# Optimization experiments

Measured on AMD Instinct MI355X. Metric: run time of the kernel, lower is better.

## Reference

```python
import jax
import jax.numpy as jnp
from jax import lax

D_MODEL = 1024
BATCH = 2
SEQ = 16384
DEPTH = 2

GRID_W = 64
CTX_LEN = 256
Q_BLOCK = 128
WINDOW = 128
ROPE_BASE = 10000.0
EPS = 1e-6
NEG_INF = -1e30

MLA_HEADS = 8
MLA_NOPE = 64
MLA_ROPE = 32
MLA_V = 64
MLA_Q_RANK = 256
MLA_KV_RANK = 256

GQA_HEADS = 8
GQA_KV_HEADS = 2
GQA_DIM = 64

WIN_HEADS = 8
WIN_KV_HEADS = 2
WIN_DIM = 64

CONV_CH = 512
CONV_K = 3

AB_MIX = MLA_HEADS * MLA_V + GQA_HEADS * GQA_DIM
AB_SPLIT = (MLA_Q_RANK, MLA_KV_RANK, MLA_ROPE,
            GQA_HEADS * GQA_DIM, GQA_KV_HEADS * GQA_DIM, GQA_KV_HEADS * GQA_DIM,
            AB_MIX)
AB_IN = sum(AB_SPLIT)
CD_MIX = WIN_HEADS * WIN_DIM + CONV_CH
CD_SPLIT = (WIN_HEADS * WIN_DIM, WIN_KV_HEADS * WIN_DIM, WIN_KV_HEADS * WIN_DIM,
            CONV_CH, CONV_CH, CONV_CH, CD_MIX)
CD_IN = sum(CD_SPLIT)


def rmsnorm(x, gain=None):
    xf = x.astype(jnp.float32)
    y = xf * lax.rsqrt(jnp.mean(xf * xf, axis=-1, keepdims=True) + EPS)
    if gain is not None:
        y = y * gain.astype(jnp.float32)
    return y.astype(x.dtype)


def adaln(x, mod):
    shift, scale, gate = jnp.split(mod, 3, axis=-1)
    return rmsnorm(x) * (1.0 + scale) + shift, gate


def split_cols(t, sizes):
    out, off = [], 0
    for n in sizes:
        out.append(t[..., off:off + n])
        off += n
    return out


def grid_positions(n):
    rows = n // GRID_W
    row = jnp.repeat(jnp.arange(rows, dtype=jnp.float32), GRID_W)
    col = jnp.tile(jnp.arange(GRID_W, dtype=jnp.float32), rows)
    return row, col


def rope_1d(x, pos):
    half = x.shape[-1] // 2
    inv = ROPE_BASE ** (-jnp.arange(half, dtype=jnp.float32) / half)
    ang = pos[:, None] * inv[None, :]
    cos = jnp.cos(ang)[:, None, :].astype(x.dtype)
    sin = jnp.sin(ang)[:, None, :].astype(x.dtype)
    x1, x2 = x[..., :half], x[..., half:]
    return jnp.concatenate([x1 * cos - x2 * sin, x2 * cos + x1 * sin], axis=-1)


def axial_rope(x, row, col):
    half = x.shape[-1] // 2
    return jnp.concatenate([rope_1d(x[..., :half], row), rope_1d(x[..., half:], col)], axis=-1)


def rope_tail(x, rot_dim, row, col):
    return jnp.concatenate([x[..., :-rot_dim], axial_rope(x[..., -rot_dim:], row, col)], axis=-1)


def ctx_attention(q, k, v, sink=None):
    b, l, h, d = q.shape
    hk = k.shape[2]
    g = h // hk
    qg = q.reshape(b, l, hk, g, d)
    s = jnp.einsum('bqkgd,bnkd->bkgqn', qg, k, preferred_element_type=jnp.float32) * (d ** -0.5)
    if sink is not None:
        sk = jnp.broadcast_to(sink.reshape(hk, g).astype(jnp.float32)[None, :, :, None, None], (b, hk, g, l, 1))
        p = jax.nn.softmax(jnp.concatenate([s, sk], axis=-1), axis=-1)[..., :l]
    else:
        p = jax.nn.softmax(s, axis=-1)
    o = jnp.einsum('bkgqn,bnkd->bqkgd', p.astype(v.dtype), v)
    return o.reshape(b, l, h, v.shape[-1])


def joint_dense_attention(q, k, v, kc, vc):
    b, s, h, d = q.shape
    hk = k.shape[2]
    g = h // hk
    nb = s // Q_BLOCK
    kk = jnp.concatenate([kc, k], axis=1)
    vv = jnp.concatenate([vc, v], axis=1)
    qb = jnp.moveaxis(q.reshape(b, nb, Q_BLOCK, hk, g, d), 1, 0)

    def block(qi):
        sc = jnp.einsum('bqkgd,bnkd->bkgqn', qi, kk, preferred_element_type=jnp.float32) * (d ** -0.5)
        p = jax.nn.softmax(sc, axis=-1)
        return jnp.einsum('bkgqn,bnkd->bqkgd', p.astype(vv.dtype), vv)

    o = lax.map(block, qb)
    return jnp.moveaxis(o, 0, 1).reshape(b, s, h, v.shape[-1])


def joint_window_attention(q, k, v, kc, vc, sink):
    b, s, h, d = q.shape
    hk = k.shape[2]
    g = h // hk
    nb = s // Q_BLOCK
    l = kc.shape[1]
    pad = ((0, 0), (Q_BLOCK, Q_BLOCK), (0, 0), (0, 0))
    kp, vp = jnp.pad(k, pad), jnp.pad(v, pad)

    def bands(t):
        return jnp.concatenate(
            [t[:, j * Q_BLOCK: j * Q_BLOCK + s].reshape(b, nb, Q_BLOCK, hk, t.shape[-1]) for j in range(3)], axis=2)

    kb = jnp.moveaxis(bands(kp), 1, 0)
    vb = jnp.moveaxis(bands(vp), 1, 0)
    qb = jnp.moveaxis(q.reshape(b, nb, Q_BLOCK, hk, g, d), 1, 0)
    blk = jnp.arange(nb)[:, None, None] * Q_BLOCK
    qpos = blk + jnp.arange(Q_BLOCK)[None, :, None]
    kpos = blk - Q_BLOCK + jnp.arange(3 * Q_BLOCK)[None, None, :]
    mask = (jnp.abs(qpos - kpos) <= WINDOW) & (kpos >= 0) & (kpos < s)
    sink_l = sink.reshape(hk, g).astype(jnp.float32)
    scale = d ** -0.5

    def block(args):
        qi, ki, vi, mi = args
        s_loc = jnp.einsum('bqkgd,bmkd->bkgqm', qi, ki, preferred_element_type=jnp.float32) * scale
        s_loc = jnp.where(mi[None, None, None], s_loc, NEG_INF)
        s_ctx = jnp.einsum('bqkgd,blkd->bkgql', qi, kc, preferred_element_type=jnp.float32) * scale
        s_snk = jnp.broadcast_to(sink_l[None, :, :, None, None], (b, hk, g, Q_BLOCK, 1))
        p = jax.nn.softmax(jnp.concatenate([s_ctx, s_loc, s_snk], axis=-1), axis=-1)
        return (jnp.einsum('bkgql,blkd->bqkgd', p[..., :l].astype(vc.dtype), vc)
                + jnp.einsum('bkgqm,bmkd->bqkgd', p[..., l:l + 3 * Q_BLOCK].astype(vi.dtype), vi))

    o = lax.map(block, (qb, kb, vb, mask))
    return jnp.moveaxis(o, 0, 1).reshape(b, s, h, v.shape[-1])


def short_conv(u, w):
    ch = u.shape[-1]
    return lax.conv_general_dilated(u, w[:, None, :].astype(u.dtype), window_strides=(1,),
                                    padding=((CONV_K // 2, CONV_K // 2),),
                                    dimension_numbers=('NWC', 'WIO', 'NWC'), feature_group_count=ch)


def heads_ab(pp, cq_gain, ckv_gain, w_uq, w_ukv, q_gain, k_gain, qg_gain, kg_gain):
    cq, ckv, kr, gq, gk, gv, gate = split_cols(pp, AB_SPLIT)
    lead = pp.shape[:-1]
    qa = (rmsnorm(cq, cq_gain) @ w_uq).reshape(lead + (MLA_HEADS, MLA_NOPE + MLA_ROPE))
    kv = (rmsnorm(ckv, ckv_gain) @ w_ukv).reshape(lead + (MLA_HEADS, MLA_NOPE + MLA_V))
    kr_h = jnp.broadcast_to(kr[..., None, :], lead + (MLA_HEADS, MLA_ROPE))
    ka = jnp.concatenate([kv[..., :MLA_NOPE], kr_h], axis=-1)
    va = kv[..., MLA_NOPE:]
    qb = rmsnorm(gq.reshape(lead + (GQA_HEADS, GQA_DIM)), qg_gain)
    kb = rmsnorm(gk.reshape(lead + (GQA_KV_HEADS, GQA_DIM)), kg_gain)
    vb = gv.reshape(lead + (GQA_KV_HEADS, GQA_DIM))
    return rmsnorm(qa, q_gain), rmsnorm(ka, k_gain), va, qb, kb, vb, gate


def ab_layer(x, xc, mod, mod_c, w_in, w_out, cq_gain, ckv_gain, w_uq, w_ukv, q_gain, k_gain,
             qg_gain, kg_gain, row, col, update_ctx):
    b, s, _ = x.shape
    h, gate = adaln(x, mod)
    hc, gate_c = adaln(xc, mod_c)
    wts = (cq_gain, ckv_gain, w_uq, w_ukv, q_gain, k_gain, qg_gain, kg_gain)
    qa, ka, va, qb, kb, vb, g = heads_ab(h @ w_in, *wts)
    qac, kac, vac, qbc, kbc, vbc, gc = heads_ab(hc @ w_in, *wts)
    qa, ka = rope_tail(qa, MLA_ROPE, row, col), rope_tail(ka, MLA_ROPE, row, col)
    qb, kb = axial_rope(qb, row, col), axial_rope(kb, row, col)
    oa = joint_dense_attention(qa, ka, va, kac, vac).reshape(b, s, -1)
    ob = joint_dense_attention(qb, kb, vb, kbc, vbc).reshape(b, s, -1)
    mix = jnp.concatenate([oa, ob], axis=-1) * jax.nn.silu(g)
    x = x + gate * (mix @ w_out)
    if update_ctx:
        l = xc.shape[1]
        oac = ctx_attention(qac, kac, vac).reshape(b, l, -1)
        obc = ctx_attention(qbc, kbc, vbc).reshape(b, l, -1)
        mixc = jnp.concatenate([oac, obc], axis=-1) * jax.nn.silu(gc)
        xc = xc + gate_c * (mixc @ w_out)
    return x, xc


def heads_cd(pp, q_gain, k_gain):
    pq, pk, pv, gb, gcc, gh, gate = split_cols(pp, CD_SPLIT)
    lead = pp.shape[:-1]
    q = rmsnorm(pq.reshape(lead + (WIN_HEADS, WIN_DIM)), q_gain)
    k = rmsnorm(pk.reshape(lead + (WIN_KV_HEADS, WIN_DIM)), k_gain)
    v = pv.reshape(lead + (WIN_KV_HEADS, WIN_DIM))
    return q, k, v, gb, gcc, gh, gate


def cd_layer(x, xc, mod, mod_c, w_in, w_out, q_gain, k_gain, sink, conv_w, row, col, update_ctx):
    b, s, _ = x.shape
    h, gate = adaln(x, mod)
    hc, gate_c = adaln(xc, mod_c)
    q, k, v, gb, gcv, gh, g = heads_cd(h @ w_in, q_gain, k_gain)
    qc, kc, vc, gbc, gcvc, ghc, gc = heads_cd(hc @ w_in, q_gain, k_gain)
    q, k = axial_rope(q, row, col), axial_rope(k, row, col)
    oc = joint_window_attention(q, k, v, kc, vc, sink).reshape(b, s, -1)
    od = gb * short_conv(gcv * gh, conv_w)
    mix = jnp.concatenate([oc, od], axis=-1) * jax.nn.silu(g)
    x = x + gate * (mix @ w_out)
    if update_ctx:
        l = xc.shape[1]
        occ = ctx_attention(qc, kc, vc, sink).reshape(b, l, -1)
        odc = gbc * short_conv(gcvc * ghc, conv_w)
        mixc = jnp.concatenate([occ, odc], axis=-1) * jax.nn.silu(gc)
        xc = xc + gate_c * (mixc @ w_out)
    return x, xc


def setup_inputs(seed: int = 0) -> dict:
    key = jax.random.key(seed)
    ks = iter(jax.random.split(key, 32))
    f32 = jnp.float32
    n_ab = (DEPTH + 1) // 2
    n_cd = DEPTH // 2

    def nrm(shape, scale):
        return jax.random.normal(next(ks), shape, f32) * scale

    def gain(shape):
        return 1.0 + 0.1 * jax.random.normal(next(ks), shape, f32)

    return {
        'x': nrm((BATCH, SEQ, D_MODEL), 1.0),
        'c': nrm((BATCH, D_MODEL), 1.0),
        'ctx': nrm((BATCH, CTX_LEN, D_MODEL), 1.0),
        'c_ctx': nrm((D_MODEL,), 1.0),
        'mod_w': nrm((DEPTH, D_MODEL, 3 * D_MODEL), D_MODEL ** -0.5),
        'mod_b': nrm((DEPTH, 3 * D_MODEL), 0.02),
        'ab_w_in': nrm((n_ab, D_MODEL, AB_IN), D_MODEL ** -0.5),
        'ab_w_out': nrm((n_ab, AB_MIX, D_MODEL), AB_MIX ** -0.5),
        'mla_cq_gain': gain((n_ab, MLA_Q_RANK)),
        'mla_ckv_gain': gain((n_ab, MLA_KV_RANK)),
        'mla_w_uq': nrm((n_ab, MLA_Q_RANK, MLA_HEADS * (MLA_NOPE + MLA_ROPE)), MLA_Q_RANK ** -0.5),
        'mla_w_ukv': nrm((n_ab, MLA_KV_RANK, MLA_HEADS * (MLA_NOPE + MLA_V)), MLA_KV_RANK ** -0.5),
        'mla_q_gain': gain((n_ab, MLA_NOPE + MLA_ROPE)),
        'mla_k_gain': gain((n_ab, MLA_NOPE + MLA_ROPE)),
        'gqa_q_gain': gain((n_ab, GQA_DIM)),
        'gqa_k_gain': gain((n_ab, GQA_DIM)),
        'cd_w_in': nrm((n_cd, D_MODEL, CD_IN), D_MODEL ** -0.5),
        'cd_w_out': nrm((n_cd, CD_MIX, D_MODEL), CD_MIX ** -0.5),
        'win_q_gain': gain((n_cd, WIN_DIM)),
        'win_k_gain': gain((n_cd, WIN_DIM)),
        'win_sink': nrm((n_cd, WIN_HEADS), 0.5),
        'conv_w': nrm((n_cd, CONV_K, CONV_CH), CONV_K ** -0.5),
    }


def reference(x, c, ctx, c_ctx, mod_w, mod_b, ab_w_in, ab_w_out, mla_cq_gain, mla_ckv_gain,
              mla_w_uq, mla_w_ukv, mla_q_gain, mla_k_gain, gqa_q_gain, gqa_k_gain,
              cd_w_in, cd_w_out, win_q_gain, win_k_gain, win_sink, conv_w):
    n = x.shape[1]
    row, col = grid_positions(n)
    sc = jax.nn.silu(c)
    scc = jax.nn.silu(c_ctx)
    xc = ctx
# ... rest of the reference not shown
```

## Files before the change

### kernel.hip

```cpp
#include <hip/hip_runtime.h>
#include <hip/hip_cooperative_groups.h>
#include <cstdio>
#include <cstdint>
namespace cg = cooperative_groups;

typedef unsigned short u16;
using bf16x8 = __attribute__((ext_vector_type(8))) short;
using s16x4  = __attribute__((ext_vector_type(4))) short;
using f32x16 = __attribute__((ext_vector_type(16))) float;
using u32x4  = __attribute__((ext_vector_type(4))) unsigned;
using u32x2  = __attribute__((ext_vector_type(2))) unsigned;

constexpr int NB = 2, SEQ = 16384, DM = 1024, CL = 256;
constexpr int NLAT = NB * SEQ;
constexpr int NROW = NLAT + NB * CL;
constexpr int KVLEN = CL + SEQ;
constexpr int KV2LEN = KVLEN + 128;
constexpr int LD_AB = 2432, LD_CD = 3328;
constexpr float EPS = 1e-6f;
constexpr float QS_A = 0.14724461f;
constexpr float QS_B = 0.18033688f;
constexpr float LOG2E = 1.4426950408889634f;

constexpr size_t OFF_MODV      = 0;
// ... 375 lines not shown
    for (int k = 0; k < 2; ++k) rope_cs(pos, invM[k], !isctx, cM[k], sM[k]);
    const u16* pp = PP + (size_t)r * LD_AB;
    const u32x2 wq = *(const u32x2*)(pp + lane * 4), wk = *(const u32x2*)(pp + 256 + lane * 4);
    float s1 = bflo(wq[0]) * bflo(wq[0]) + bfhi(wq[0]) * bfhi(wq[0]) + bflo(wq[1]) * bflo(wq[1]) + bfhi(wq[1]) * bfhi(wq[1]);
    float s2 = bflo(wk[0]) * bflo(wk[0]) + bfhi(wk[0]) * bfhi(wk[0]) + bflo(wk[1]) * bflo(wk[1]) + bfhi(wk[1]) * bfhi(wk[1]);
    s1 = wave_sum(s1); s2 = wave_sum(s2);
    const float rstd_cq = rsqrtf(s1 * (1.f / 256) + EPS), rstd_ckv = rsqrtf(s2 * (1.f / 256) + EPS);
    { const u16* qa = QAR + (size_t)r * 768 + h * 96;
      const u32x4 nv = *(const u32x4*)(qa + 8 * t); const unsigned w1 = *(const unsigned*)(qa + 64 + rb), w2 = *(const unsigned*)(qa + 64 + rb + 8);
      float n[8] = {bflo(nv[0]) * rstd_cq, bfhi(nv[0]) * rstd_cq, bflo(nv[1]) * rstd_cq, bfhi(nv[1]) * rstd_cq, bflo(nv[2]) * rstd_cq, bfhi(nv[2]) * rstd_cq, bflo(nv[3]) * rstd_cq, bfhi(nv[3]) * rstd_cq};
      u16* dq = isctx ? QCA + ((size_t)(b * 8 + h) * CL + s) * 96 : QA + ((size_t)(b * 8 + h) * SEQ + s) * 96;
      head96(n, bflo(w1) * rstd_cq, bfhi(w1) * rstd_cq, bflo(w2) * rstd_cq, bfhi(w2) * rstd_cq, dq, t, rb, qgn, qgr, cM, sM, QS_A); }
    { const u16* kv = KVR + (size_t)r * 1024 + h * 128;
      const u32x4 nv = *(const u32x4*)(kv + 8 * t), vv = *(const u32x4*)(kv + 64 + 8 * t);
      const unsigned w1 = *(const unsigned*)(pp + 512 + rb), w2 = *(const unsigned*)(pp + 512 + rb + 8);
      float n[8] = {bflo(nv[0]) * rstd_ckv, bfhi(nv[0]) * rstd_ckv, bflo(nv[1]) * rstd_ckv, bfhi(nv[1]) * rstd_ckv, bflo(nv[2]) * rstd_ckv, bfhi(nv[2]) * rstd_ckv, bflo(nv[3]) * rstd_ckv, bfhi(nv[3]) * rstd_ckv};
      const size_t kr = (size_t)(b * 8 + h) * KVLEN + kpos;
      head96(n, bflo(w1), bfhi(w1), bflo(w2), bfhi(w2), KA + kr * 96, t, rb, kgn, kgr, cM, sM, 1.f);
      const u32x4 vo = {cvtpk(bflo(vv[0]) * rstd_ckv, bfhi(vv[0]) * rstd_ckv), cvtpk(bflo(vv[1]) * rstd_ckv, bfhi(vv[1]) * rstd_ckv),
                        cvtpk(bflo(vv[2]) * rstd_ckv, bfhi(vv[2]) * rstd_ckv), cvtpk(bflo(vv[3]) * rstd_ckv, bfhi(vv[3]) * rstd_ckv)};
      *(u32x4*)(VA + kr * 64 + 8 * t) = vo; }
    { u16* dg = isctx ? QCB + ((size_t)(b * 8 + h) * CL + s) * 64 : QB + ((size_t)(b * 8 + h) * SEQ + s) * 64;
      head64(pp + 544 + h * 64, dg, gb, gqg, cG, sG, QS_B); }
    if (h < 2) {
      const size_t kr = (size_t)(b * 2 + h) * KVLEN + kpos;
      head64(pp + 1056 + h * 64, KB + kr * 64, gb, gkg, cG, sG, 1.f);
      *(u32x4*)(VB + kr * 64 + 8 * t) = *(const u32x4*)(pp + 1184 + h * 64 + 8 * t);
    }
  }
}

__device__ void finalize1(const Params& p) {
  const int tid = opaque_tid(), lane = tid & 63, gw = blockIdx.x * 8 + (tid >> 6), nw = gridDim.x * 8;
  const int h = lane >> 3, t = lane & 7;
  char* ws = p.ws;
  const u16* PP = (const u16*)(ws + OFF_PP);
  u16* Q2 = (u16*)(ws + OFF_Q2); u16* K2 = (u16*)(ws + OFF_K2); u16* V2 = (u16*)(ws + OFF_V2);
  u16* MIX = (u16*)(ws + OFF_H);
  const int gb = t < 4 ? 4 * t : 32 + 4 * (t - 4);
  float qg[8], kg[8], invG[4];
#pragma unroll
  for (int e = 0; e < 8; ++e) { const int d = gb + (e & 3) + (e >> 2) * 16; qg[e] = p.win_q_gain[d]; kg[e] = p.win_k_gain[d]; }
#pragma unroll
  for (int e = 0; e < 4; ++e) invG[e] = exp2f(-(float)(4 * (t & 3) + e) * (13.287712379549449f / 16.f));
  float cw[3][8];
#pragma unroll
  for (int j = 0; j < 3; ++j)
#pragma unroll
    for (int e = 0; e < 8; ++e) cw[j][e] = p.conv_w[j * 512 + lane * 8 + e];
  for (int r = gw; r < NROW + 512; r += nw) {
    if (r >= NROW) {
      int slab = (r - NROW) >> 7, pr = (r - NROW) & 127;
      size_t kr = (size_t)slab * KV2LEN + KVLEN + pr;
      K2[kr * 64 + lane] = 0; V2[kr * 64 + lane] = 0;
      continue;
    }
    const bool isctx = r >= NLAT;
    int b, s, kpos; float pos = 0.f;
    if (!isctx) { b = r >> 14; s = r & 16383; kpos = CL + s; pos = t < 4 ? (float)(s >> 6) : (float)(s & 63); }
    else { int rc = r - NLAT; b = rc >> 8; s = rc & 255; kpos = s; }
    float cG[4], sG[4];
#pragma unroll
    for (int e = 0; e < 4; ++e) rope_cs(pos, invG[e], !isctx, cG[e], sG[e]);
    const u16* pp = PP + (size_t)r * LD_CD;
    if (!isctx) head64(pp + h * 64, Q2 + ((size_t)(b * 8 + h) * SEQ + s) * 64, gb, qg, cG, sG, QS_B);
    if (h < 2) {
      const size_t kr = (size_t)(b * 2 + h) * KV2LEN + kpos;
      head64(pp + 512 + h * 64, K2 + kr * 64, gb, kg, cG, sG, 1.f);
      *(u32x4*)(V2 + kr * 64 + 8 * t) = *(const u32x4*)(pp + 640 + h * 64 + 8 * t);
    }
    if (!isctx) {
      const int c0 = lane * 8;
      float y[8];
#pragma unroll
      for (int e = 0; e < 8; ++e) y[e] = 0.f;
#pragma unroll
      for (int j = 0; j < 3; ++j) {
        const int sj = s + j - 1;
        if (sj >= 0 && sj < SEQ) {
          const u16* pj = pp + (ptrdiff_t)(j - 1) * LD_CD;
          u32x4 a = *(const u32x4*)(pj + 1280 + c0), bb = *(const u32x4*)(pj + 1792 + c0);
#pragma unroll
          for (int e = 0; e < 4; ++e) {
            y[2 * e]     += bflo(a[e]) * bflo(bb[e]) * cw[j][2 * e];
            y[2 * e + 1] += bfhi(a[e]) * bfhi(bb[e]) * cw[j][2 * e + 1];
          }
        }
      }
      u32x4 gbv = *(const u32x4*)(pp + 768 + c0), gt = *(const u32x4*)(pp + 2304 + 512 + c0);
      u32x4 o;
#pragma unroll
      for (int e = 0; e < 4; ++e) {
        float v0 = bflo(gbv[e]) * y[2 * e] * silu_f(bflo(gt[e]));
        float v1 = bfhi(gbv[e]) * y[2 * e + 1] * silu_f(bfhi(gt[e]));
        o[e] = cvtpk(v0, v1);
      }
      *(u32x4*)(MIX + (size_t)r * 1024 + 512 + c0) = o;
    }
  }
}

#define KSWZ(row, colB) ((row) * 272 + (colB))
__device__ __forceinline__ int v_st2(int k, int c) { const int kk = k; return ((kk >> 3) * 2 + (c >> 5)) * 512 + ((kk & 7) * 32 + (c & 31)) * 2; }
__device__ __forceinline__ int v_rd_base(int lane) { return ((lane & 3) << 3) | (((lane >> 2) & 3) << 6) | (((lane >> 4) & 1) << 5) | (((lane >> 5) & 1) << 8); }
constexpr int v_rd_off2(int d0, int ks, int half) { return d0 * 512 + ks * 2048 + half * 1024; }
template <int OFF> __device__ __forceinline__ s16x4 tr_read(int vb) {
  s16x4 r; asm volatile("ds_read_b64_tr_b16 %0, %1 offset:%2" : "=&v"(r) : "v"(vb), "i"(OFF) : "memory"); return r;
}
template <int D0> __device__ __forceinline__ void pv_one(f32x16& od, int vb, bf16x8 pa0, bf16x8 pa1, bf16x8 pa2, bf16x8 pa3) {
  const s16x4 l0 = tr_read<v_rd_off2(D0, 0, 0)>(vb), h0 = tr_read<v_rd_off2(D0, 0, 1)>(vb), l1 = tr_read<v_rd_off2(D0, 1, 0)>(vb), h1 = tr_read<v_rd_off2(D0, 1, 1)>(vb);
  const s16x4 l2 = tr_read<v_rd_off2(D0, 2, 0)>(vb), h2 = tr_read<v_rd_off2(D0, 2, 1)>(vb), l3 = tr_read<v_rd_off2(D0, 3, 0)>(vb), h3 = tr_read<v_rd_off2(D0, 3, 1)>(vb);
  asm volatile("s_waitcnt lgkmcnt(0)" ::: "memory"); SBAR();
#define PK(L, H) (bf16x8){L[0], L[1], L[2], L[3], H[0], H[1], H[2], H[3]}
  od = __builtin_amdgcn_mfma_f32_32x32x16_bf16(pa0, PK(l0, h0), od, 0, 0, 0);
  od = __builtin_amdgcn_mfma_f32_32x32x16_bf16(pa1, PK(l1, h1), od, 0, 0, 0);
  od = __builtin_amdgcn_mfma_f32_32x32x16_bf16(pa2, PK(l2, h2), od, 0, 0, 0);
  od = __builtin_amdgcn_mfma_f32_32x32x16_bf16(pa3, PK(l3, h3), od, 0, 0, 0);
#undef PK
}
__device__ __forceinline__ void pv_all(f32x16* o, int vb, bf16x8 pa0, bf16x8 pa1, bf16x8 pa2, bf16x8 pa3) {
  pv_one<0>(o[0], vb, pa0, pa1, pa2, pa3); pv_one<1>(o[1], vb, pa0, pa1, pa2, pa3);
}
__device__ __forceinline__ void pv_exp(f32x16* o, int vb, bf16x8 pa0, bf16x8 pa1, bf16x8 pa2, bf16x8 pa3, f32x16& n0, f32x16& n1) {
#define PK(L, H) (bf16x8){L[0], L[1], L[2], L[3], H[0], H[1], H[2], H[3]}
  { const s16x4 l0 = tr_read<v_rd_off2(0, 0, 0)>(vb), h0 = tr_read<v_rd_off2(0, 0, 1)>(vb), l1 = tr_read<v_rd_off2(0, 1, 0)>(vb), h1 = tr_read<v_rd_off2(0, 1, 1)>(vb);
    const s16x4 l2 = tr_read<v_rd_off2(0, 2, 0)>(vb), h2 = tr_read<v_rd_off2(0, 2, 1)>(vb), l3 = tr_read<v_rd_off2(0, 3, 0)>(vb), h3 = tr_read<v_rd_off2(0, 3, 1)>(vb);
#pragma unroll
    for (int r = 0; r < 8; ++r) n0[r] = __builtin_amdgcn_exp2f(n0[r]);
    asm volatile("s_waitcnt lgkmcnt(0)" ::: "memory"); SBAR();
    o[0] = __builtin_amdgcn_mfma_f32_32x32x16_bf16(pa0, PK(l0, h0), o[0], 0, 0, 0);
    o[0] = __builtin_amdgcn_mfma_f32_32x32x16_bf16(pa1, PK(l1, h1), o[0], 0, 0, 0);
    o[0] = __builtin_amdgcn_mfma_f32_32x32x16_bf16(pa2, PK(l2, h2), o[0], 0, 0, 0);
    o[0] = __builtin_amdgcn_mfma_f32_32x32x16_bf16(pa3, PK(l3, h3), o[0], 0, 0, 0); }
  { const s16x4 l0 = tr_read<v_rd_off2(1, 0, 0)>(vb), h0 = tr_read<v_rd_off2(1, 0, 1)>(vb), l1 = tr_read<v_rd_off2(1, 1, 0)>(vb), h1 = tr_read<v_rd_off2(1, 1, 1)>(vb);
    const s16x4 l2 = tr_read<v_rd_off2(1, 2, 0)>(vb), h2 = tr_read<v_rd_off2(1, 2, 1)>(vb), l3 = tr_read<v_rd_off2(1, 3, 0)>(vb), h3 = tr_read<v_rd_off2(1, 3, 1)>(vb);
#pragma unroll
    for (int r = 8; r < 16; ++r) n0[r] = __builtin_amdgcn_exp2f(n0[r]);
    asm volatile("s_waitcnt lgkmcnt(0)" ::: "memory"); SBAR();
    o[1] = __builtin_amdgcn_mfma_f32_32x32x16_bf16(pa0, PK(l0, h0), o[1], 0, 0, 0);
    o[1] = __builtin_amdgcn_mfma_f32_32x32x16_bf16(pa1, PK(l1, h1), o[1], 0, 0, 0);
    o[1] = __builtin_amdgcn_mfma_f32_32x32x16_bf16(pa2, PK(l2, h2), o[1], 0, 0, 0);
    o[1] = __builtin_amdgcn_mfma_f32_32x32x16_bf16(pa3, PK(l3, h3), o[1], 0, 0, 0); }
#undef PK
#pragma unroll
  for (int r = 0; r < 16; ++r) n1[r] = __builtin_amdgcn_exp2f(n1[r]);
}

__device__ __forceinline__ void expall(f32x16& p0, f32x16& p1) {
#pragma unroll
  for (int r = 0; r < 16; ++r) p0[r] = __builtin_amdgcn_exp2f(p0[r]);
#pragma unroll
  for (int r = 0; r < 16; ++r) p1[r] = __builtin_amdgcn_exp2f(p1[r]);
}
__device__ __forceinline__ void finishSM(f32x16& p0, f32x16& p1, float& lsum, bf16x8& pa0, bf16x8& pa1, bf16x8& pa2, bf16x8& pa3) {
  float ps = 0;
#pragma unroll
  for (int r = 0; r < 16; ++r) ps += p0[r];
#pragma unroll
  for (int r = 0; r < 16; ++r) ps += p1[r];
  lsum += ps;
#define PK4(P, BASE, OUT) do { u32x4 w = {cvtpk(P[BASE + 0], P[BASE + 1]), cvtpk(P[BASE + 2], P[BASE + 3]), cvtpk(P[BASE + 4], P[BASE + 5]), cvtpk(P[BASE + 6], P[BASE + 7])}; \
    OUT = *reinterpret_cast<bf16x8*>(&w); } while (0)
  PK4(p0, 0, pa0); PK4(p0, 8, pa1); PK4(p1, 0, pa2); PK4(p1, 8, pa3);
#undef PK4
}
template <int NQK>
__device__ __forceinline__ void qkt(f32x16& p0, f32x16& p1, const char* Ks, const bf16x8* qr, int r32, int hi, const float shift) {
  p0 = f32x16{}; p1 = f32x16{};
#pragma unroll
  for (int d0 = 0; d0 < NQK; ++d0) { int cb = (d0 * 16 + hi * 8) * 2;
    bf16x8 b0 = *reinterpret_cast<const bf16x8*>(Ks + KSWZ(r32, cb));
    bf16x8 b1 = *reinterpret_cast<const bf16x8*>(Ks + KSWZ(32 + r32, cb));
    p0 = __builtin_amdgcn_mfma_f32_32x32x16_bf16(b0, qr[d0], p0, 0, 0, 0);
    p1 = __builtin_amdgcn_mfma_f32_32x32x16_bf16(b1, qr[d0], p1, 0, 0, 0); }
  if (__builtin_expect(shift != 0.f, 0)) {
#pragma unroll
    for (int r = 0; r < 16; ++r) { p0[r] -= shift; p1[r] -= shift; }
  }
}

#define PK4X(P, BASE, OUT) do { u32x4 w_ = {cvtpk(P[BASE + 0], P[BASE + 1]), cvtpk(P[BASE + 2], P[BASE + 3]), cvtpk(P[BASE + 4], P[BASE + 5]), cvtpk(P[BASE + 6], P[BASE + 7])}; \
    OUT = *reinterpret_cast<bf16x8*>(&w_); } while (0)
template <int NQK>
__device__ __forceinline__ void qkt_fin(f32x16& n0, f32x16& n1, const char* Ks, const bf16x8* qr, int r32, int hi, const float shift,
                                        f32x16& o0, f32x16& o1, float& lsum, bf16x8& pa0, bf16x8& pa1, bf16x8& pa2, bf16x8& pa3) {
  n0 = f32x16{}; n1 = f32x16{};
  float ps = 0.f;
  bf16x8 kc0 = *reinterpret_cast<const bf16x8*>(Ks + KSWZ(r32, (hi * 8) * 2));
  bf16x8 kc1 = *reinterpret_cast<const bf16x8*>(Ks + KSWZ(32 + r32, (hi * 8) * 2));
#pragma unroll
  for (int d0 = 0; d0 < NQK; ++d0) {
    bf16x8 kn0 = kc0, kn1 = kc1;
    if (d0 + 1 < NQK) { const int cb = ((d0 + 1) * 16 + hi * 8) * 2;
      kn0 = *reinterpret_cast<const bf16x8*>(Ks + KSWZ(r32, cb)); kn1 = *reinterpret_cast<const bf16x8*>(Ks + KSWZ(32 + r32, cb)); }
    n0 = __builtin_amdgcn_mfma_f32_32x32x16_bf16(kc0, qr[d0], n0, 0, 0, 0);
    n1 = __builtin_amdgcn_mfma_f32_32x32x16_bf16(kc1, qr[d0], n1, 0, 0, 0);
#define PIN(X) asm volatile("" : "+v"(X))
    if (NQK == 6) {
      if (d0 == 0) { PK4X(o0, 0, pa0); }
      if (d0 == 1) { PIN(o0); PK4X(o0, 8, pa1); }
      if (d0 == 2) { _Pragma("unroll") for (int r = 0; r < 16; ++r) ps += o0[r]; }
      if (d0 == 3) { PIN(o1); PK4X(o1, 0, pa2); _Pragma("unroll") for (int r = 0; r < 8; ++r) ps += o1[r]; }
      if (d0 == 4) { PIN(o1); PK4X(o1, 8, pa3); _Pragma("unroll") for (int r = 8; r < 16; ++r) ps += o1[r]; }
    } else {
      if (d0 == 0) { PK4X(o0, 0, pa0); PK4X(o0, 8, pa1); }
      if (d0 == 1) { _Pragma("unroll") for (int r = 0; r < 16; ++r) ps += o0[r]; }
      if (d0 == 2) { PIN(o1); PK4X(o1, 0, pa2); _Pragma("unroll") for (int r = 0; r < 8; ++r) ps += o1[r]; }
      if (d0 == 3) { PIN(o1); PK4X(o1, 8, pa3); _Pragma("unroll") for (int r = 8; r < 16; ++r) ps += o1[r]; }
    }
#undef PIN
    asm volatile("" : "+v"(ps), "+v"(pa0), "+v"(pa1), "+v"(pa2), "+v"(pa3));
    kc0 = kn0; kc1 = kn1;
    SBAR();
  }
  lsum += ps;
  if (__builtin_expect(shift != 0.f, 0)) {
#pragma unroll
    for (int r = 0; r < 16; ++r) { n0[r] -= shift; n1[r] -= shift; }
  }
}

template <int NQK, int MODE, int LDG>
__device__ __forceinline__ void attn_body(const u16* __restrict__ Qb, const u16* __restrict__ Kh, const u16* __restrict__ Vh,
                                          const int NT, const int q0, const float sink2, const float mbound,
                                          u16* __restrict__ mix0, const u16* __restrict__ gate0, char* lds) {
  constexpr int DK = NQK * 16;
  constexpr int SHM_V = 8192, SHM_K = 17408;
  int tid_ = threadIdx.x; asm volatile("" : "+v"(tid_));
  const int tid = tid_, wid = __builtin_amdgcn_readfirstlane(tid >> 6), lane = tid & 63, r32 = lane & 31, hi = lane >> 5;
  char* V_lds = lds; char* K_lds = lds + 5 * SHM_V;
  float* wsf = (float*)(lds + 5 * SHM_V + 5 * SHM_K) + wid * 64; float* li_l = wsf;
  float lsum = 0; f32x16 o[2] = {}; bf16x8 qr[NQK];
  const float shift = mbound > 80.f ? mbound - 80.f : 0.f;
  const u16* Qw = Qb + (size_t)(wid * 32 + r32) * DK + hi * 8;
#pragma unroll
  for (int d0 = 0; d0 < NQK; ++d0) qr[d0] = *(const bf16x8*)(Qw + d0 * 16);
  const int srow = tid >> 3, sc8 = tid & 7;
  const int kst0 = KSWZ(srow, sc8 * 16), kst1 = KSWZ(srow, 128 + sc8 * 16), vst = v_st2(srow, sc8 * 8);
  const int vb0 = (int)(uintptr_t)V_lds + v_rd_base(lane);
  const bool k1on = (NQK == 6) && (sc8 < 4);
  const unsigned koff0 = srow * DK + sc8 * 8, voff0 = srow * 64 + sc8 * 8;
  struct { bf16x8 k0, k1, v0; } st[2];
#define TROW(j) (MODE == 0 ? (j) * 64 : ((j) < 4 ? (j) * 64 : q0 + 128 + ((j) - 4) * 64))
#define SLOAD(i, kr) do { const u16* kp_ = Kh + (unsigned)((kr) * DK); st[i].k0 = *(const bf16x8*)(kp_ + koff0);   \
    if (k1on) st[i].k1 = *(const bf16x8*)(kp_ + koff0 + 64);                                                           \
    const u16* vp_ = Vh + (unsigned)((kr) * 64); st[i].v0 = *(const bf16x8*)(vp_ + voff0); } while (0)
#define SWRITE(b, i) do { *(bf16x8*)(K_lds + (b) * SHM_K + kst0) = st[i].k0; if (k1on) *(bf16x8*)(K_lds + (b) * SHM_K + kst1) = st[i].k1; \
    *(bf16x8*)(V_lds + (b) * SHM_V + vst) = st[i].v0; } while (0)
#define MASKT(P0, P1, j) do { if (MODE == 1 && (j) >= 4) { const int kb_ = q0 - 128 + ((j) - 4) * 64, qp_ = q0 + wid * 32 + r32;    \
    _Pragma("unroll") for (int r = 0; r < 16; ++r) { int k0_ = kb_ + crow(r, hi), k1_ = k0_ + 32; int d0_ = qp_ - k0_, d1_ = qp_ - k1_; \
      bool ok0 = (d0_ <= 128) && (d0_ >= -128) && (k0_ >= 0) && (k0_ < SEQ); bool ok1 = (d1_ <= 128) && (d1_ >= -128) && (k1_ >= 0) && (k1_ < SEQ); \
      P0[r] = ok0 ? P0[r] : -1e30f; P1[r] = ok1 ? P1[r] : -1e30f; } } } while (0)
  f32x16 pA0, pA1, pB0, pB1; bf16x8 pa0, pa1, pa2, pa3;
#define NXS(x) ((x) + 1 == 5 ? 0 : (x) + 1)
  __syncthreads();
  SLOAD(0, TROW(0)); asm volatile("s_waitcnt vmcnt(0)" ::: "memory"); SWRITE(0, 0);
  SLOAD(0, TROW(1)); SWRITE(1, 0);
  SLOAD(0, TROW(2)); SWRITE(2, 0);
  if (3 < NT) SLOAD(0, TROW(3));
  if (4 < NT) SLOAD(1, TROW(4));
  __syncthreads();
  qkt<NQK>(pA0, pA1, K_lds, qr, r32, hi, shift); MASKT(pA0, pA1, 0); expall(pA0, pA1);
  int c = 0;
  for (int j = 1; j + 1 < NT; j += 2) {
    const int sj = NXS(c), sj1 = NXS(sj), sj2 = NXS(sj1), sj3 = NXS(sj2);
    SBAR(); SWRITE(sj2, 0); if (j + 3 < NT) SWRITE(sj3, 1); SBAR();
    qkt_fin<NQK>(pB0, pB1, K_lds + sj * SHM_K, qr, r32, hi, shift, pA0, pA1, lsum, pa0, pa1, pa2, pa3); MASKT(pB0, pB1, j); SBAR();
    if (j + 4 < NT) SLOAD(0, TROW(j + 4)); SBAR();
    pv_exp(o, vb0 + c * SHM_V, pa0, pa1, pa2, pa3, pB0, pB1);
    SBAR();
    qkt_fin<NQK>(pA0, pA1, K_lds + sj1 * SHM_K, qr, r32, hi, shift, pB0, pB1, lsum, pa0, pa1, pa2, pa3); MASKT(pA0, pA1, j + 1); SBAR();
    if (j + 5 < NT) SLOAD(1, TROW(j + 5)); SBAR();
    pv_exp(o, vb0 + sj * SHM_V, pa0, pa1, pa2, pa3, pA0, pA1);
    __syncthreads();
    c = sj1;
  }
  { const int sl = NXS(c);
    SBAR(); qkt_fin<NQK>(pB0, pB1, K_lds + sl * SHM_K, qr, r32, hi, shift, pA0, pA1, lsum, pa0, pa1, pa2, pa3); MASKT(pB0, pB1, NT - 1); SBAR();
    pv_all(o, vb0 + c * SHM_V, pa0, pa1, pa2, pa3); expall(pB0, pB1);
    finishSM(pB0, pB1, lsum, pa0, pa1, pa2, pa3); SBAR();
    pv_all(o, vb0 + sl * SHM_V, pa0, pa1, pa2, pa3); }
#undef NXS
  float l_reg;
  { auto rr = __builtin_amdgcn_permlane32_swap(__float_as_uint(lsum), __float_as_uint(lsum), false, false);
    l_reg = __uint_as_float(rr[0]) + __uint_as_float(rr[1]); }
  if (MODE == 1) l_reg += __builtin_amdgcn_exp2f(sink2 - shift);
  if (hi == 0) li_l[r32] = l_reg; asm volatile("s_waitcnt lgkmcnt(0)" ::: "memory");
  float rli[16];
#pragma unroll
  for (int r = 0; r < 16; ++r) rli[r] = __builtin_amdgcn_rcpf(li_l[crow(r, hi)]);
#pragma unroll
  for (int r = 0; r < 16; ++r) { const int orow = wid * 32 + crow(r, hi);
#pragma unroll
    for (int d0 = 0; d0 < 2; ++d0) {
      const float g = bf2f(gate0[(size_t)orow * LDG + d0 * 32 + r32]);
      mix0[(size_t)orow * 1024 + d0 * 32 + r32] = f2bf(o[d0][r] * rli[r] * silu_f(g));
    } }
#undef TROW
#undef SLOAD
#undef SWRITE
#undef MASKT
}

__global__ void __launch_bounds__(512, 1) mega(Params p) {
  extern __shared__ __attribute__((aligned(16))) char lds[];
  cg::grid_group grid = cg::this_grid();
  const int bid = blockIdx.x, nblk = gridDim.x;
  char* ws = p.ws;
  float* modv = (float*)(ws + OFF_MODV);
  u16* H = (u16*)(ws + OFF_H);
  u16* PP = (u16*)(ws + OFF_PP);
  float* XC1 = (float*)(ws + OFF_XC1);
  unsigned* gcnt = (unsigned*)(ws + OFF_END);
  if (bid == 0 && threadIdx.x == 0) __hip_atomic_store(gcnt, 0u, __ATOMIC_RELAXED, __HIP_MEMORY_SCOPE_AGENT);

  if (p.ph_lo <= 0 && 0 < p.ph_hi) {
  for (int u = bid; u < 192; u += nblk) mod_unit(p, u, lds);
  }
  if (p.ph_lo <= 0 && 0 + 1 < p.ph_hi) grid.sync();
  if (p.ph_lo <= 1 && 1 < p.ph_hi) {
  for (int u = bid; u < 2064; u += nblk) transpose_unit(p, u, lds);
  adaln_phase(p.x, nullptr, p.ctx, modv, H);
  }
  if (p.ph_lo <= 1 && 1 + 1 < p.ph_hi) gbar(gcnt, 1u * gridDim.x);
  if (p.ph_lo <= 2 && 2 < p.ph_hi) {
  { TileIter ti(130, 19); GPre g; int nt = 0, mt = 0; const u16* Wt = (const u16*)(ws + OFF_WT_IN_AB);
    if (ti.valid()) { ti.get(mt, nt); gemm_preload(H, 1024, Wt, 1024, mt * 256, nt * 128, g); }
    while (ti.valid()) {
      f32x16 acc[2][2]; const int m0 = mt * 256, n0 = nt * 128;
      gemm_tile<0>(H, 1024, Wt, 1024, 1024, m0, n0, acc, lds, g);
      ti.next(); if (ti.valid()) { ti.get(mt, nt); gemm_preload(H, 1024, Wt, 1024, mt * 256, nt * 128, g); }
      epi_bf16(acc, PP, LD_AB, m0, n0, lds);
    } }
  }
  if (p.ph_lo <= 2 && 2 + 1 < p.ph_hi) gbar(gcnt, 2u * gridDim.x);
  if (p.ph_lo <= 3 && 3 < p.ph_hi) {
  { TileIter ti(130, 14); GPre g; int nt = 0, mt = 0;
    const u16* Wq = (const u16*)(ws + OFF_WT_UQ); const u16* Wkv = (const u16*)(ws + OFF_WT_UKV);
    if (ti.valid()) { ti.get(mt, nt); gemm_preload(nt < 6 ? PP : PP + 256, LD_AB, nt < 6 ? Wq : Wkv, 256, mt * 256, (nt < 6 ? nt : nt - 6) * 128, g); }
    while (ti.valid()) {
      f32x16 acc[2][2]; const int m0 = mt * 256, cn = nt, n0 = (nt < 6 ? nt : nt - 6) * 128;
      gemm_tile<0>(cn < 6 ? PP : PP + 256, LD_AB, cn < 6 ? Wq : Wkv, 256, 256, m0, n0, acc, lds, g);
      ti.next(); if (ti.valid()) { ti.get(mt, nt); gemm_preload(nt < 6 ? PP : PP + 256, LD_AB, nt < 6 ? Wq : Wkv, 256, mt * 256, (nt < 6 ? nt : nt - 6) * 128, g); }
      if (cn < 6) epi_bf16(acc, H, 768, m0, n0, lds); else epi_bf16(acc, (u16*)p.out, 1024, m0, n0, lds);
    } }
  }
  if (p.ph_lo <= 3 && 3 + 1 < p.ph_hi) gbar(gcnt, 3u * gridDim.x);
  if (p.ph_lo <= 4 && 4 < p.ph_hi) {
  finalize0(p);
  }
  if (p.ph_lo <= 4 && 4 + 1 < p.ph_hi) gbar(gcnt, 4u * gridDim.x);
  if (p.ph_lo <= 5 && 5 < p.ph_hi) {
  const float mbA = LOG2E * 9.7979590f * 1.02f * vmaxabs(p.q_gain, 96) * vmaxabs(p.k_gain, 96);
  const float mbB = LOG2E * 8.f * 1.02f * vmaxabs(p.gq_gain, 64) * vmaxabs(p.gk_gain, 64);
  for (int it = bid; it < 2080; it += nblk) {
    int b, h, kvh, nt, qoff; bool mla, isctx;
    if (it < 2048) {
      const int round = it >> 8, blk = it & 255, xcd = blk & 7, cl = blk >> 3;
      isctx = false; nt = KVLEN / 64;
      if (round < 4) { const int pair = xcd * 2 + (round >> 1); b = pair >> 3; h = pair & 7; kvh = h; qoff = ((round & 1) * 32 + cl) * 256; mla = true; }
      else { const int g = round - 4, pi = xcd >> 1, idx = (xcd & 1) * 128 + g * 32 + cl; b = pi >> 1; kvh = pi & 1; h = kvh * 4 + (idx >> 6); qoff = (idx & 63) * 256; mla = false; }
    } else {
      const int ci = it - 2048; b = (ci >> 3) & 1; h = ci & 7; mla = ci < 16; kvh = mla ? h : (h >> 2); isctx = true; nt = CL / 64; qoff = 0;
    }
    const size_t r0 = isctx ? (size_t)NLAT + b * CL : (size_t)b * SEQ + qoff;
    const size_t qrow = isctx ? (size_t)(b * 8 + h) * CL : (size_t)(b * 8 + h) * SEQ + qoff;
    if (mla) {
      const u16* Qp = (const u16*)(ws + (isctx ? OFF_QCA : OFF_QA)) + qrow * 96;
      attn_body<6, 0, LD_AB>(Qp, (const u16*)(ws + OFF_KA) + (size_t)(b * 8 + kvh) * KVLEN * 96, (const u16*)(ws + OFF_VA) + (size_t)(b * 8 + kvh) * KVLEN * 64,
                             nt, 0, 0.f, mbA, H + r0 * 1024 + h * 64, PP + r0 * LD_AB + 1312 + h * 64, lds);
    } else {
      const u16* Qp = (const u16*)(ws + (isctx ? OFF_QCB : OFF_QB)) + qrow * 64;
      attn_body<4, 0, LD_AB>(Qp, (const u16*)(ws + OFF_KB) + (size_t)(b * 2 + kvh) * KVLEN * 64, (const u16*)(ws + OFF_VB) + (size_t)(b * 2 + kvh) * KVLEN * 64,
                             nt, 0, 0.f, mbB, H + r0 * 1024 + 512 + h * 64, PP + r0 * LD_AB + 1312 + 512 + h * 64, lds);
    }
  }
  }
  if (p.ph_lo <= 5 && 5 + 1 < p.ph_hi) gbar(gcnt, 5u * gridDim.x);
  if (p.ph_lo <= 6 && 6 < p.ph_hi) {
  { TileIter ti(130, 8); GPre g; int nt = 0, mt = 0; const u16* Wt = (const u16*)(ws + OFF_WT_OUT_AB);
    if (ti.valid()) { ti.get(mt, nt); gemm_preload(H, 1024, Wt, 1024, mt * 256, nt * 128, g); }
    while (ti.valid()) {
      f32x16 acc[2][2]; const int m0 = mt * 256, n0 = nt * 128; const bool lat = m0 < NLAT;
      const int tid_ = opaque_tid(), wid_ = tid_ >> 6, lane_ = tid_ & 63;
      const size_t eoff = (size_t)((lat ? m0 : m0 - NLAT) + (wid_ & 3) * 64 + (lane_ >> 4)) * 1024 + n0 + (wid_ >> 2) * 64 + 4 * (lane_ & 15);
      ResPre rp;
      gemm_tile<1>(H, 1024, Wt, 1024, 1024, m0, n0, acc, lds, g, (lat ? p.x : p.ctx) + eoff, &rp);
      ti.next(); if (ti.valid()) { ti.get(mt, nt); gemm_preload(H, 1024, Wt, 1024, mt * 256, nt * 128, g); }
      if (lat) epi_res<false, true>(acc, rp, (u16*)(ws + OFF_X1B) + eoff, modv + (m0 >> 14) * 3072 + 2048, n0, lds);
      else epi_res<false, false>(acc, rp, XC1 + eoff, modv + 2 * 3072 + 2048, n0, lds);
    } }
  }
  if (p.ph_lo <= 6 && 6 + 1 < p.ph_hi) gbar(gcnt, 6u * gridDim.x);
  if (p.ph_lo <= 7 && 7 < p.ph_hi) {
  adaln_phase(nullptr, (const u16*)(ws + OFF_X1B), XC1, modv + 3 * 3072, H);
  }
  if (p.ph_lo <= 7 && 7 + 1 < p.ph_hi) gbar(gcnt, 7u * gridDim.x);
  if (p.ph_lo <= 8 && 8 < p.ph_hi) {
  { TileIter ti(130, 26); GPre g; int nt = 0, mt = 0; const u16* Wt = (const u16*)(ws + OFF_WT_IN_CD);
    if (ti.valid()) { ti.get(mt, nt); gemm_preload(H, 1024, Wt, 1024, mt * 256, nt * 128, g); }
    while (ti.valid()) {
      f32x16 acc[2][2]; const int m0 = mt * 256, n0 = nt * 128;
      gemm_tile<0>(H, 1024, Wt, 1024, 1024, m0, n0, acc, lds, g);
      ti.next(); if (ti.valid()) { ti.get(mt, nt); gemm_preload(H, 1024, Wt, 1024, mt * 256, nt * 128, g); }
      epi_bf16(acc, PP, LD_CD, m0, n0, lds);
    } }
  }
  if (p.ph_lo <= 8 && 8 + 1 < p.ph_hi) gbar(gcnt, 8u * gridDim.x);
  if (p.ph_lo <= 9 && 9 < p.ph_hi) {
  finalize1(p);
  }
  if (p.ph_lo <= 9 && 9 + 1 < p.ph_hi) gbar(gcnt, 9u * gridDim.x);
  if (p.ph_lo <= 10 && 10 < p.ph_hi) {
  const float mbW = LOG2E * 8.f * 1.02f * vmaxabs(p.win_q_gain, 64) * vmaxabs(p.win_k_gain, 64);
  for (int it = bid; it < 1024; it += nblk) {
    const int g = it >> 8, blk = it & 255, xcd = blk & 7, cl = blk >> 3;
    const int pi = xcd >> 1, b = pi >> 1, kvh = pi & 1, idx = (xcd & 1) * 128 + g * 32 + cl;
    const int h = kvh * 4 + (idx >> 6), qblk = idx & 63;
    const size_t r0 = (size_t)b * SEQ + qblk * 256;
    attn_body<4, 1, LD_CD>((const u16*)(ws + OFF_Q2) + ((size_t)(b * 8 + h) * SEQ + qblk * 256) * 64,
                    (const u16*)(ws + OFF_K2) + (size_t)(b * 2 + kvh) * KV2LEN * 64, (const u16*)(ws + OFF_V2) + (size_t)(b * 2 + kvh) * KV2LEN * 64,
                    12, qblk * 256, p.win_sink[h] * LOG2E, mbW, H + r0 * 1024 + h * 64, PP + r0 * LD_CD + 2304 + h * 64, lds);
  }
  }
  if (p.ph_lo <= 10 && 10 + 1 < p.ph_hi) gbar(gcnt, 10u * gridDim.x);
  if (p.ph_lo <= 11 && 11 < p.ph_hi) {
  { TileIter ti(128, 8); GPre g; int nt = 0, mt = 0; const u16* Wt = (const u16*)(ws + OFF_WT_OUT_CD);
    if (ti.valid()) { ti.get(mt, nt); gemm_preload(H, 1024, Wt, 1024, mt * 256, nt * 128, g); }
    while (ti.valid()) {
      f32x16 acc[2][2]; const int m0 = mt * 256, n0 = nt * 128;
      const int tid_ = opaque_tid(), wid_ = tid_ >> 6, lane_ = tid_ & 63;
      const size_t eoff = (size_t)(m0 + (wid_ & 3) * 64 + (lane_ >> 4)) * 1024 + n0 + (wid_ >> 2) * 64 + 4 * (lane_ & 15);
      ResPre rp;
      gemm_tile<2>(H, 1024, Wt, 1024, 1024, m0, n0, acc, lds, g, (const u16*)(ws + OFF_X1B) + eoff, &rp);
      ti.next(); if (ti.valid()) { ti.get(mt, nt); gemm_preload(H, 1024, Wt, 1024, mt * 256, nt * 128, g); }
      epi_res<true, false>(acc, rp, p.out + eoff, modv + 3 * 3072 + (m0 >> 14) * 3072 + 2048, n0, lds);
    } }
  }
}

extern "C" void kernel_launch(void* const* d_in, const int* in_sizes, int n_in, void* d_out, int out_size, void* d_ws, size_t ws_size, hipStream_t stream) {
  static int grid_blocks = 0;
  if (!grid_blocks) {
    if (n_in != 22 || out_size != NLAT * DM || ws_size < OFF_END + 4096) {
      fprintf(stderr, "kernel_launch: shape/ws mismatch n_in %d out %d ws %zu need %zu\n", n_in, out_size, ws_size, (size_t)OFF_END);
      return;
    }
    if (hipFuncSetAttribute((const void*)mega, hipFuncAttributeMaxDynamicSharedMemorySize, LDS_BYTES) != hipSuccess) {
      fprintf(stderr, "kernel_launch: hipFuncSetAttribute failed\n"); return;
    }
    int dev = 0, cus = 0, per_cu = 0;
    (void)hipGetDevice(&dev);
    (void)hipDeviceGetAttribute(&cus, hipDeviceAttributeMultiprocessorCount, dev);
    (void)hipOccupancyMaxActiveBlocksPerMultiprocessor(&per_cu, mega, 512, LDS_BYTES);
    if (per_cu < 1) { fprintf(stderr, "kernel_launch: occupancy 0\n"); return; }
    grid_blocks = cus;
  }
  Params p{};
  p.x = (const float*)d_in[0]; p.c = (const float*)d_in[1]; p.ctx = (const float*)d_in[2]; p.c_ctx = (const float*)d_in[3];
  p.mod_w = (const float*)d_in[4]; p.mod_b = (const float*)d_in[5]; p.ab_w_in = (const float*)d_in[6]; p.ab_w_out = (const float*)d_in[7];
  p.cq_gain = (const float*)d_in[8]; p.ckv_gain = (const float*)d_in[9]; p.w_uq = (const float*)d_in[10]; p.w_ukv = (const float*)d_in[11];
  p.q_gain = (const float*)d_in[12]; p.k_gain = (const float*)d_in[13]; p.gq_gain = (const float*)d_in[14]; p.gk_gain = (const float*)d_in[15];
  p.cd_w_in = (const float*)d_in[16]; p.cd_w_out = (const float*)d_in[17]; p.win_q_gain = (const float*)d_in[18]; p.win_k_gain = (const float*)d_in[19];
  p.win_sink = (const float*)d_in[20]; p.conv_w = (const float*)d_in[21];
  p.out = (float*)d_out; p.ws = (char*)d_ws;
#if MULTI_LAUNCH
  for (int ph = 0; ph < 12; ++ph) {
    p.ph_lo = ph; p.ph_hi = ph + 1;
    hipLaunchKernelGGL(mega, dim3(grid_blocks), dim3(512), LDS_BYTES, stream, p);
  }
#else
  p.ph_lo = 0; p.ph_hi = 12;
  void* args[] = {&p};
  hipError_t e = hipLaunchCooperativeKernel((void*)mega, dim3(grid_blocks), dim3(512), args, LDS_BYTES, stream);
  if (e != hipSuccess) fprintf(stderr, "cooperative launch failed: %s (grid %d)\n", hipGetErrorString(e), grid_blocks);
#endif
}
```

Measured before the change: 4.255 ms.

## Process 512 query rows per work item in GQA attention to reuse K/V tiles

Adds a second attention body for the GQA latent attention in which each 8-wave block handles two 32-row query groups per wave (512 query rows) against each staged K/V tile, interleaving the two groups' QK and PV steps in the software pipeline. The GQA part of the work list drops from 1024 to 512 items, so each K/V tile read from memory and written to LDS serves twice as many queries. MLA and context work items are unchanged. The cost is higher register pressure from two sets of accumulators and Q fragments, and fewer, longer work items, which may leave the load less evenly spread across blocks.

```diff
diff --git a/kernel.hip b/kernel.hip
--- a/kernel.hip
+++ b/kernel.hip
@@ -701,6 +701,88 @@
 #undef MASKT
 }
 
+template <int NQK, int LDG>
+__device__ __forceinline__ void attn_body2(const u16* __restrict__ Qb, const u16* __restrict__ Kh, const u16* __restrict__ Vh,
+                                           const int NT, const float mbound, u16* __restrict__ mix0, const u16* __restrict__ gate0, char* lds) {
+  constexpr int DK = NQK * 16;
+  constexpr int SHM_V = 8192, SHM_K = 17408;
+  int tid_ = threadIdx.x; asm volatile("" : "+v"(tid_));
+  const int tid = tid_, wid = __builtin_amdgcn_readfirstlane(tid >> 6), lane = tid & 63, r32 = lane & 31, hi = lane >> 5;
+  char* V_lds = lds; char* K_lds = lds + 5 * SHM_V;
+  float* wsf = (float*)(lds + 5 * SHM_V + 5 * SHM_K) + wid * 64;
+  float lsA = 0, lsB = 0; f32x16 oA[2] = {}, oB[2] = {}; bf16x8 qA[NQK], qB[NQK];
+  const float shift = mbound > 80.f ? mbound - 80.f : 0.f;
+  const u16* Qw = Qb + (size_t)(wid * 64 + r32) * DK + hi * 8;
+#pragma unroll
+  for (int d0 = 0; d0 < NQK; ++d0) { qA[d0] = *(const bf16x8*)(Qw + d0 * 16); qB[d0] = *(const bf16x8*)(Qw + 32 * DK + d0 * 16); }
+  const int srow = tid >> 3, sc8 = tid & 7;
+  const int kst0 = KSWZ(srow, sc8 * 16), kst1 = KSWZ(srow, 128 + sc8 * 16), vst = v_st2(srow, sc8 * 8);
+  const int vb0 = (int)(uintptr_t)V_lds + v_rd_base(lane);
+  const bool k1on = (NQK == 6) && (sc8 < 4);
+  const unsigned koff0 = srow * DK + sc8 * 8, voff0 = srow * 64 + sc8 * 8;
+  struct { bf16x8 k0, k1, v0; } st[2];
+#define SLOAD(i, kr) do { const u16* kp_ = Kh + (unsigned)((kr) * DK); st[i].k0 = *(const bf16x8*)(kp_ + koff0);   \
+    if (k1on) st[i].k1 = *(const bf16x8*)(kp_ + koff0 + 64);                                                           \
+    const u16* vp_ = Vh + (unsigned)((kr) * 64); st[i].v0 = *(const bf16x8*)(vp_ + voff0); } while (0)
+#define SWRITE(b, i) do { *(bf16x8*)(K_lds + (b) * SHM_K + kst0) = st[i].k0; if (k1on) *(bf16x8*)(K_lds + (b) * SHM_K + kst1) = st[i].k1; \
+    *(bf16x8*)(V_lds + (b) * SHM_V + vst) = st[i].v0; } while (0)
+#define NXS(x) ((x) + 1 == 5 ? 0 : (x) + 1)
+#define UNIT(PN0, PN1, QN, KS, PO0, PO1, LSO, OO, VS) do {                                                                      \
+    qkt_fin<NQK>(PN0, PN1, K_lds + (KS) * SHM_K, QN, r32, hi, shift, PO0, PO1, LSO, pa0, pa1, pa2, pa3); SBAR();               \
+    pv_exp(OO, vb0 + (VS) * SHM_V, pa0, pa1, pa2, pa3, PN0, PN1); SBAR(); } while (0)
+  f32x16 pA0, pA1, pB0, pB1; bf16x8 pa0, pa1, pa2, pa3;
+  __syncthreads();
+  SLOAD(0, 0); asm volatile("s_waitcnt vmcnt(0)" ::: "memory"); SWRITE(0, 0);
+  SLOAD(0, 64); SWRITE(1, 0);
+  SLOAD(0, 128); SWRITE(2, 0);
+  if (3 < NT) SLOAD(0, 3 * 64);
+  if (4 < NT) SLOAD(1, 4 * 64);
+  __syncthreads();
+  qkt<NQK>(pA0, pA1, K_lds, qA, r32, hi, shift); expall(pA0, pA1);
+  int c = 0;
+  for (int i = 0; 2 * i + 2 < NT; ++i) {
+    const int s1 = NXS(c), s2 = NXS(s1), s3 = NXS(s2), s4 = NXS(s3);
+    SBAR(); if (2 * i + 3 < NT) SWRITE(s3, 0); if (2 * i + 4 < NT) SWRITE(s4, 1); SBAR();
+    UNIT(pB0, pB1, qB, c, pA0, pA1, lsA, oA, c);
+    if (2 * i + 5 < NT) SLOAD(0, (2 * i + 5) * 64); SBAR();
+    UNIT(pA0, pA1, qA, s1, pB0, pB1, lsB, oB, c);
+    if (2 * i + 6 < NT) SLOAD(1, (2 * i + 6) * 64); SBAR();
+    UNIT(pB0, pB1, qB, s1, pA0, pA1, lsA, oA, s1);
+    UNIT(pA0, pA1, qA, s2, pB0, pB1, lsB, oB, s1);
+    __syncthreads();
+    c = s2;
+  }
+  { const int s1 = NXS(c);
+    UNIT(pB0, pB1, qB, c, pA0, pA1, lsA, oA, c);
+    UNIT(pA0, pA1, qA, s1, pB0, pB1, lsB, oB, c);
+    UNIT(pB0, pB1, qB, s1, pA0, pA1, lsA, oA, s1);
+    finishSM(pB0, pB1, lsB, pa0, pa1, pa2, pa3); SBAR();
+    pv_all(oB, vb0 + s1 * SHM_V, pa0, pa1, pa2, pa3); }
+#undef UNIT
+#undef NXS
+#undef SLOAD
+#undef SWRITE
+  float lA, lB;
+  { auto rr = __builtin_amdgcn_permlane32_swap(__float_as_uint(lsA), __float_as_uint(lsA), false, false); lA = __uint_as_float(rr[0]) + __uint_as_float(rr[1]); }
+  { auto rr = __builtin_amdgcn_permlane32_swap(__float_as_uint(lsB), __float_as_uint(lsB), false, false); lB = __uint_as_float(rr[0]) + __uint_as_float(rr[1]); }
+  if (hi == 0) { wsf[r32] = lA; wsf[32 + r32] = lB; }
+  asm volatile("s_waitcnt lgkmcnt(0)" ::: "memory");
+#pragma unroll
+  for (int g = 0; g < 2; ++g) {
+    float rli[16];
+#pragma unroll
+    for (int r = 0; r < 16; ++r) rli[r] = __builtin_amdgcn_rcpf(wsf[g * 32 + crow(r, hi)]);
+#pragma unroll
+    for (int r = 0; r < 16; ++r) { const int orow = wid * 64 + g * 32 + crow(r, hi);
+#pragma unroll
+      for (int d0 = 0; d0 < 2; ++d0) {
+        const float gt = bf2f(gate0[(size_t)orow * LDG + d0 * 32 + r32]);
+        const float ov = g == 0 ? oA[d0][r] : oB[d0][r];
+        mix0[(size_t)orow * 1024 + d0 * 32 + r32] = f2bf(ov * rli[r] * silu_f(gt));
+      } }
+  }
+}
+
 __global__ void __launch_bounds__(512, 1) mega(Params p) {
   extern __shared__ __attribute__((aligned(16))) char lds[];
   cg::grid_group grid = cg::this_grid();
@@ -752,26 +834,29 @@
   if (p.ph_lo <= 5 && 5 < p.ph_hi) {
   const float mbA = LOG2E * 9.7979590f * 1.02f * vmaxabs(p.q_gain, 96) * vmaxabs(p.k_gain, 96);
   const float mbB = LOG2E * 8.f * 1.02f * vmaxabs(p.gq_gain, 64) * vmaxabs(p.gk_gain, 64);
-  for (int it = bid; it < 2080; it += nblk) {
-    int b, h, kvh, nt, qoff; bool mla, isctx;
-    if (it < 2048) {
+  for (int it = bid; it < 1568; it += nblk) {
+    if (it < 1024) {
       const int round = it >> 8, blk = it & 255, xcd = blk & 7, cl = blk >> 3;
-      isctx = false; nt = KVLEN / 64;
-      if (round < 4) { const int pair = xcd * 2 + (round >> 1); b = pair >> 3; h = pair & 7; kvh = h; qoff = ((round & 1) * 32 + cl) * 256; mla = true; }
-      else { const int g = round - 4, pi = xcd >> 1, idx = (xcd & 1) * 128 + g * 32 + cl; b = pi >> 1; kvh = pi & 1; h = kvh * 4 + (idx >> 6); qoff = (idx & 63) * 256; mla = false; }
+      const int pair = xcd * 2 + (round >> 1), b = pair >> 3, h = pair & 7, qoff = ((round & 1) * 32 + cl) * 256;
+      const size_t r0 = (size_t)b * SEQ + qoff;
+      attn_body<6, 0, LD_AB>((const u16*)(ws + OFF_QA) + ((size_t)(b * 8 + h) * SEQ + qoff) * 96,
+                             (const u16*)(ws + OFF_KA) + (size_t)(b * 8 + h) * KVLEN * 96, (const u16*)(ws + OFF_VA) + (size_t)(b * 8 + h) * KVLEN * 64,
+                             KVLEN / 64, 0, 0.f, mbA, H + r0 * 1024 + h * 64, PP + r0 * LD_AB + 1312 + h * 64, lds);
+    } else if (it < 1536) {
+      const int i2 = it - 1024, g = i2 >> 8, blk = i2 & 255, xcd = blk & 7, cl = blk >> 3;
+      const int pi = xcd >> 1, b = pi >> 1, kvh = pi & 1, idx = (xcd & 1) * 64 + g * 32 + cl;
+      const int h = kvh * 4 + (idx >> 5), qoff = (idx & 31) * 512;
+      const size_t r0 = (size_t)b * SEQ + qoff;
+      attn_body2<4, LD_AB>((const u16*)(ws + OFF_QB) + ((size_t)(b * 8 + h) * SEQ + qoff) * 64,
+                           (const u16*)(ws + OFF_KB) + (size_t)(b * 2 + kvh) * KVLEN * 64, (const u16*)(ws + OFF_VB) + (size_t)(b * 2 + kvh) * KVLEN * 64,
+                           KVLEN / 64, mbB, H + r0 * 1024 + 512 + h * 64, PP + r0 * LD_AB + 1312 + 512 + h * 64, lds);
     } else {
-      const int ci = it - 2048; b = (ci >> 3) & 1; h = ci & 7; mla = ci < 16; kvh = mla ? h : (h >> 2); isctx = true; nt = CL / 64; qoff = 0;
-    }
-    const size_t r0 = isctx ? (size_t)NLAT + b * CL : (size_t)b * SEQ + qoff;
-    const size_t qrow = isctx ? (size_t)(b * 8 + h) * CL : (size_t)(b * 8 + h) * SEQ + qoff;
-    if (mla) {
-      const u16* Qp = (const u16*)(ws + (isctx ? OFF_QCA : OFF_QA)) + qrow * 96;
-      attn_body<6, 0, LD_AB>(Qp, (const u16*)(ws + OFF_KA) + (size_t)(b * 8 + kvh) * KVLEN * 96, (const u16*)(ws + OFF_VA) + (size_t)(b * 8 + kvh) * KVLEN * 64,
-                             nt, 0, 0.f, mbA, H + r0 * 1024 + h * 64, PP + r0 * LD_AB + 1312 + h * 64, lds);
-    } else {
-      const u16* Qp = (const u16*)(ws + (isctx ? OFF_QCB : OFF_QB)) + qrow * 64;
-      attn_body<4, 0, LD_AB>(Qp, (const u16*)(ws + OFF_KB) + (size_t)(b * 2 + kvh) * KVLEN * 64, (const u16*)(ws + OFF_VB) + (size_t)(b * 2 + kvh) * KVLEN * 64,
-                             nt, 0, 0.f, mbB, H + r0 * 1024 + 512 + h * 64, PP + r0 * LD_AB + 1312 + 512 + h * 64, lds);
+      const int ci = it - 1536, b = (ci >> 3) & 1, h = ci & 7; const bool mla = ci < 16; const int kvh = mla ? h : (h >> 2);
+      const size_t r0 = (size_t)NLAT + b * CL, qrow = (size_t)(b * 8 + h) * CL;
+      if (mla) attn_body<6, 0, LD_AB>((const u16*)(ws + OFF_QCA) + qrow * 96, (const u16*)(ws + OFF_KA) + (size_t)(b * 8 + kvh) * KVLEN * 96,
+                                      (const u16*)(ws + OFF_VA) + (size_t)(b * 8 + kvh) * KVLEN * 64, CL / 64, 0, 0.f, mbA, H + r0 * 1024 + h * 64, PP + r0 * LD_AB + 1312 + h * 64, lds);
+      else attn_body<4, 0, LD_AB>((const u16*)(ws + OFF_QCB) + qrow * 64, (const u16*)(ws + OFF_KB) + (size_t)(b * 2 + kvh) * KVLEN * 64,
+                                  (const u16*)(ws + OFF_VB) + (size_t)(b * 2 + kvh) * KVLEN * 64, CL / 64, 0, 0.f, mbB, H + r0 * 1024 + 512 + h * 64, PP + r0 * LD_AB + 1312 + 512 + h * 64, lds);
     }
   }
   }
```

Result: faster. 4.170 ms (-2.0%).
